# Kernel optimization log

Hardware: AMD Instinct MI355X
Metric: run time of the kernel (lower is better)

## Reference

```python
import jax, jax.numpy as jnp
from jax import lax
import numpy as np

D_MODEL = 1024
BATCH = 8
SEQ = 2048
DEPTH = 1
DEC_BATCH = 128
DEC_SEQ = 1
PAST_LEN = 8192
PAGE_SIZE = 128

MLA_HEADS = 8
MLA_NOPE = 64
MLA_ROPE = 32
MLA_VDIM = 64
MLA_Q_RANK = 256
MLA_KV_RANK = 128
MLA_SCALE = (MLA_NOPE + MLA_ROPE) ** -0.5
ROPE_THETA = 10000.0
Q_BLOCK = 128
GLA_HEADS = 4
GLA_DK = 64
GLA_DV = 128
GLA_GATE_RANK = 16
GLA_TAU = 16.0
GLA_CHUNK = 64

MLA_WIDTH = MLA_HEADS * MLA_VDIM
GLA_WIDTH = GLA_HEADS * GLA_DV
MIX_WIDTH = MLA_WIDTH + GLA_WIDTH
IN_SPLITS = (MLA_Q_RANK, MLA_KV_RANK, MLA_ROPE, MLA_WIDTH, GLA_HEADS * GLA_DK, GLA_HEADS * GLA_DK, GLA_WIDTH, GLA_GATE_RANK, GLA_WIDTH)
IN_WIDTH = MLA_Q_RANK + MLA_KV_RANK + MLA_ROPE + MLA_WIDTH + 2 * GLA_HEADS * GLA_DK + GLA_WIDTH + GLA_GATE_RANK + GLA_WIDTH
DEEPNORM_ALPHA = (2 * DEPTH) ** 0.25
DEEPNORM_BETA = (8 * DEPTH) ** -0.25
NORM_EPS = 1e-6


F32 = jnp.float32


def rms_norm(x, g):
    xf = x.astype(F32)
    y = xf * lax.rsqrt(jnp.mean(xf * xf, axis=-1, keepdims=True) + NORM_EPS)
    return (y * g.astype(F32)).astype(x.dtype)


def layer_norm(x, g, b):
    xf = x.astype(F32)
    mu = jnp.mean(xf, axis=-1, keepdims=True)
    var = jnp.mean(jnp.square(xf - mu), axis=-1, keepdims=True)
    y = (xf - mu) * lax.rsqrt(var + NORM_EPS)
    return (y * g.astype(F32) + b.astype(F32)).astype(x.dtype)


def rope_cos_sin(pos):
    inv = ROPE_THETA ** (-jnp.arange(0, MLA_ROPE, 2, dtype=F32) / MLA_ROPE)
    ang = pos.astype(F32)[:, None] * inv[None, :]
    return jnp.cos(ang), jnp.sin(ang)


def apply_rope(x, cos, sin):
    half = MLA_ROPE // 2
    xf = x.astype(F32)
    x1, x2 = xf[..., :half], xf[..., half:]
    return jnp.concatenate([x1 * cos - x2 * sin, x2 * cos + x1 * sin], axis=-1).astype(x.dtype)


def ada_modulation(c, w_ada, b_ada):
    mod = jax.nn.silu(c) @ w_ada + b_ada
    shift, scale, gate = jnp.split(mod, 3, axis=-1)
    return shift, scale, gate


def project(h, cos, sin, w_in, q_norm_g, w_uq, kv_norm_g, w_gate_up, b_gate):
    B, S = h.shape[0], h.shape[1]
    z = h @ w_in
    offs = [int(o) for o in np.cumsum(IN_SPLITS)[:-1]]
    cq, ckv, kr, g_mla, gq, gk, gv, glr, g_gla = jnp.split(z, offs, axis=-1)
    q = (rms_norm(cq, q_norm_g) @ w_uq).reshape(B, S, MLA_HEADS, MLA_NOPE + MLA_ROPE)
    q_nope = q[..., :MLA_NOPE]
    q_rope = apply_rope(q[..., MLA_NOPE:], cos[:, None, :], sin[:, None, :])
    ckv = rms_norm(ckv, kv_norm_g)
    kr = apply_rope(kr, cos, sin)
    gla_q = gq.reshape(B, S, GLA_HEADS, GLA_DK) * (GLA_DK ** -0.5)
    gla_k = gk.reshape(B, S, GLA_HEADS, GLA_DK)
    gla_v = gv.reshape(B, S, GLA_HEADS, GLA_DV)
    log_a = jax.nn.log_sigmoid((glr @ w_gate_up + b_gate).astype(F32)) / GLA_TAU
    log_a = log_a.reshape(B, S, GLA_HEADS, GLA_DK)
    return q_nope, q_rope, ckv, kr, g_mla, gla_q, gla_k, gla_v, log_a, g_gla


def mla_prompt(q_nope, q_rope, ckv, kr, w_uk, w_uv):
    B, S = q_nope.shape[0], q_nope.shape[1]
    k_nope = jnp.einsum('bsr,rhn->bshn', ckv, w_uk)
    v = jnp.einsum('bsr,rhv->bshv', ckv, w_uv)
    nb = S // Q_BLOCK
    qn_b = q_nope.reshape(B, nb, Q_BLOCK, MLA_HEADS, MLA_NOPE).transpose(1, 0, 2, 3, 4)
    qr_b = q_rope.reshape(B, nb, Q_BLOCK, MLA_HEADS, MLA_ROPE).transpose(1, 0, 2, 3, 4)
    key_pos = jnp.arange(S)

    def block(args):
        i, qn, qr = args
        s = jnp.einsum('bqhn,bkhn->bhqk', qn, k_nope) + jnp.einsum('bqhp,bkp->bhqk', qr, kr)
        s = s.astype(F32) * MLA_SCALE
        q_pos = i * Q_BLOCK + jnp.arange(Q_BLOCK)
        s = jnp.where(key_pos[None, :] <= q_pos[:, None], s, -jnp.inf)
        p = jax.nn.softmax(s, axis=-1).astype(v.dtype)
        return jnp.einsum('bhqk,bkhv->bqhv', p, v)

    o = lax.map(block, (jnp.arange(nb), qn_b, qr_b))
    return o.transpose(1, 0, 2, 3, 4).reshape(B, S, MLA_HEADS, MLA_VDIM)


def mla_sample(q_nope, q_rope, ckv_new, kr_new, cache_lat, cache_kr, page_table, w_uk, w_uv):
    Bd, Sd = q_nope.shape[0], q_nope.shape[1]
    lat_past = cache_lat[page_table].reshape(Bd, -1, MLA_KV_RANK)
    kr_past = cache_kr[page_table].reshape(Bd, -1, MLA_ROPE)
    q_lat = jnp.einsum('bshn,rhn->bshr', q_nope, w_uk)
    s_past = jnp.einsum('bshr,btr->bhst', q_lat, lat_past) + jnp.einsum('bshp,btp->bhst', q_rope, kr_past)
    s_new = jnp.einsum('bshr,btr->bhst', q_lat, ckv_new) + jnp.einsum('bshp,btp->bhst', q_rope, kr_new)
    causal = jnp.tril(jnp.ones((Sd, Sd), dtype=bool))
    s_new = jnp.where(causal, s_new.astype(F32), -jnp.inf)
    s = jnp.concatenate([s_past.astype(F32), s_new], axis=-1) * MLA_SCALE
    lat_all = jnp.concatenate([lat_past, ckv_new], axis=1)
    p = jax.nn.softmax(s, axis=-1).astype(lat_all.dtype)
    o_lat = jnp.einsum('bhst,btr->bshr', p, lat_all)
    return jnp.einsum('bshr,rhv->bshv', o_lat, w_uv)


def gla_chunked(q, k, v, log_a):
    B, S = q.shape[0], q.shape[1]
    nc = S // GLA_CHUNK

    def to_chunks(t):
        d = t.shape[-1]
        return t.astype(F32).reshape(B, nc, GLA_CHUNK, GLA_HEADS, d).transpose(1, 0, 3, 2, 4)

    xs = (to_chunks(q), to_chunks(k), to_chunks(v), to_chunks(log_a))
    causal = jnp.tril(jnp.ones((GLA_CHUNK, GLA_CHUNK), dtype=bool))

    def step(state, inp):
        qc, kc, vc, gc = inp
        b = jnp.cumsum(gc, axis=2)
        o_inter = jnp.einsum('bhcd,bhde->bhce', qc * jnp.exp(b), state)
        diff = b[:, :, :, None, :] - b[:, :, None, :, :]
        dec = jnp.exp(jnp.where(causal[None, None, :, :, None], diff, -jnp.inf))
        att = jnp.einsum('bhid,bhjd,bhijd->bhij', qc, kc, dec)
        o_intra = jnp.einsum('bhij,bhje->bhie', att, vc)
        b_last = b[:, :, -1:, :]
        new_state = jnp.exp(b_last[:, :, 0, :])[..., None] * state + jnp.einsum('bhcd,bhce->bhde', kc * jnp.exp(b_last - b), vc)
        return new_state, o_inter + o_intra

    s0 = jnp.zeros((B, GLA_HEADS, GLA_DK, GLA_DV), F32)
    s_fin, o = lax.scan(step, s0, xs)
    o = o.transpose(1, 0, 3, 2, 4).reshape(B, S, GLA_HEADS, GLA_DV)
    return o.astype(v.dtype), s_fin.astype(v.dtype)


def gla_recurrent(q, k, v, log_a, state0):
    xs = tuple(t.astype(F32).transpose(1, 0, 2, 3) for t in (q, k, v, log_a))

    def step(state, inp):
        qt, kt, vt, gt = inp
        state = jnp.exp(gt)[..., None] * state + kt[..., None] * vt[..., None, :]
        return state, jnp.einsum('bhd,bhde->bhe', qt, state)

    s_fin, o = lax.scan(step, state0.astype(F32), xs)
    return o.transpose(1, 0, 2, 3).astype(v.dtype), s_fin.astype(state0.dtype)


def finish(x, mla_o, gla_o, g_mla, g_gla, gla_norm_g, w_out, gate_c, ln_g, ln_b):
    B, S = x.shape[0], x.shape[1]
    mla = mla_o.reshape(B, S, MLA_WIDTH) * jax.nn.silu(g_mla)
    gla = rms_norm(gla_o, gla_norm_g).reshape(B, S, GLA_WIDTH) * jax.nn.silu(g_gla)
    sub = jnp.concatenate([mla, gla], axis=-1) @ w_out
    return layer_norm(DEEPNORM_ALPHA * x + gate_c[:, None, :] * sub, ln_g, ln_b)


def setup_inputs(seed: int = 0) -> dict:
    key = jax.random.key(seed)
    ks = jax.random.split(key, 24)
    n_pages = PAST_LEN // PAGE_SIZE
    n_used = DEC_BATCH * n_pages
    n_phys = n_used + max(1, n_used // 4)
    nrm = jax.random.normal
    page_table = jax.random.permutation(ks[0], n_phys)[:n_used].reshape(DEC_BATCH, n_pages).astype(jnp.int32)
    return {
        "x_prompt": nrm(ks[1], (BATCH, SEQ, D_MODEL), F32),
        "x_sample": nrm(ks[2], (DEC_BATCH, DEC_SEQ, D_MODEL), F32),
        "cache_kv_latent": nrm(ks[3], (DEPTH, n_phys, PAGE_SIZE, MLA_KV_RANK), F32),
        "cache_k_rope": nrm(ks[4], (DEPTH, n_phys, PAGE_SIZE, MLA_ROPE), F32),
        "state_gla": nrm(ks[5], (DEPTH, DEC_BATCH, GLA_HEADS, GLA_DK, GLA_DV), F32),
        "page_table": page_table,
        "c_prompt": nrm(ks[6], (BATCH, D_MODEL), F32),
        "c_sample": nrm(ks[7], (DEC_BATCH, D_MODEL), F32),
        "w_ada": nrm(ks[8], (DEPTH, D_MODEL, 3 * D_MODEL), F32) * (0.5 * D_MODEL ** -0.5),
        "b_ada": nrm(ks[9], (DEPTH, 3 * D_MODEL), F32) * 0.02,
        "w_in": nrm(ks[10], (DEPTH, D_MODEL, IN_WIDTH), F32) * D_MODEL ** -0.5,
        "q_norm_g": 1.0 + 0.01 * nrm(ks[11], (DEPTH, MLA_Q_RANK), F32),
        "w_uq": nrm(ks[12], (DEPTH, MLA_Q_RANK, MLA_HEADS * (MLA_NOPE + MLA_ROPE)), F32) * MLA_Q_RANK ** -0.5,
        "kv_norm_g": 1.0 + 0.01 * nrm(ks[13], (DEPTH, MLA_KV_RANK), F32),
        "w_uk": nrm(ks[14], (DEPTH, MLA_KV_RANK, MLA_HEADS, MLA_NOPE), F32) * MLA_KV_RANK ** -0.5,
        "w_uv": nrm(ks[15], (DEPTH, MLA_KV_RANK, MLA_HEADS, MLA_VDIM), F32) * MLA_KV_RANK ** -0.5,
        "w_gate_up": nrm(ks[16], (DEPTH, GLA_GATE_RANK, GLA_HEADS * GLA_DK), F32) * GLA_GATE_RANK ** -0.5,
        "b_gate": nrm(ks[17], (DEPTH, GLA_HEADS * GLA_DK), F32) * 0.02,
        "gla_norm_g": 1.0 + 0.01 * nrm(ks[18], (DEPTH, GLA_HEADS, GLA_DV), F32),
        "w_out": nrm(ks[19], (DEPTH, MIX_WIDTH, D_MODEL), F32) * (MIX_WIDTH ** -0.5 * DEEPNORM_BETA),
        "ln_g": 1.0 + 0.01 * nrm(ks[20], (DEPTH, D_MODEL), F32),
        "ln_b": 0.01 * nrm(ks[21], (DEPTH, D_MODEL), F32),
    }


def reference(x_prompt, x_sample, cache_kv_latent, cache_k_rope, state_gla, page_table, c_prompt, c_sample,
              w_ada, b_ada, w_in, q_norm_g, w_uq, kv_norm_g, w_uk, w_uv, w_gate_up, b_gate, gla_norm_g,
              w_out, ln_g, ln_b):
    cos_p, sin_p = rope_cos_sin(jnp.arange(x_prompt.shape[1], dtype=jnp.int32))
    past_len = page_table.shape[1] * PAGE_SIZE
    cos_s, sin_s = rope_cos_sin(past_len + jnp.arange(x_sample.shape[1], dtype=jnp.int32))
    xp, xs = x_prompt, x_sample
    lat_p, kr_p, st_p, lat_s, kr_s, st_s = [], [], [], [], [], []
    for l in range(DEPTH):
        shift, scale, gate = ada_modulation(c_prompt, w_ada[l], b_ada[l])
        h = xp * (1.0 + scale[:, None, :]) + shift[:, None, :]
        qn, qr, ckv, kr, g_mla, gq, gk, gv, la, g_gla = project(h, cos_p, sin_p, w_in[l], q_norm_g[l], w_uq[l], kv_norm_g[l], w_gate_up[l], b_gate[l])
        mla_o = mla_prompt(qn, qr, ckv, kr, w_uk[l], w_uv[l])
        gla_o, s_fin = gla_chunked(gq, gk, gv, la)
        xp = finish(xp, mla_o, gla_o, g_mla, g_gla, gla_norm_g[l], w_out[l], gate, ln_g[l], ln_b[l])
# ... rest of the reference not shown
```

## Files before the change

### kernel.hip

```cpp
#include <hip/hip_runtime.h>
#include <cstdint>
#include <cstdio>

typedef __bf16 bf16x8 __attribute__((ext_vector_type(8)));
typedef __bf16 bf16x4 __attribute__((ext_vector_type(4)));
typedef __bf16 bf16x2 __attribute__((ext_vector_type(2)));
typedef float f32x16 __attribute__((ext_vector_type(16)));
typedef float f32x4 __attribute__((ext_vector_type(4)));
typedef float f32x2 __attribute__((ext_vector_type(2)));
typedef unsigned u32x4 __attribute__((ext_vector_type(4)));
typedef unsigned u32x2 __attribute__((ext_vector_type(2)));

#define NTHR 512
#define N_LAUNCHES 1
#define REP_PH (-1)
#define LDS_BYTES 143360
#define LDS_BASE 256

constexpr int DM = 1024, SEQ = 2048, NB = 8, NTOK = 16384, NDEC = 128, RT = NTOK + NDEC;
constexpr int NPAGES = 64;
constexpr float NORM_EPS = 1e-6f;
constexpr float LOG2E = 1.4426950408889634f;
constexpr float QSCALE = 0.10206207261596577f * 1.4426950408889634f;
constexpr float DN_ALPHA = 1.189207115002721f;

constexpr size_t OUT_YP = 0;
constexpr size_t OUT_YS = OUT_YP + (size_t)NTOK * 1024;
constexpr size_t OUT_LATP = OUT_YS + (size_t)NDEC * 1024;
constexpr size_t OUT_KRP = OUT_LATP + (size_t)NTOK * 128;
constexpr size_t OUT_STP = OUT_KRP + (size_t)NTOK * 32;
constexpr size_t OUT_LATS = OUT_STP + (size_t)NB * 4 * 64 * 128;
constexpr size_t OUT_KRS = OUT_LATS + (size_t)NDEC * 128;
constexpr size_t OUT_STS = OUT_KRS + (size_t)NDEC * 32;
constexpr size_t OUT_END = OUT_STS + (size_t)NDEC * 4 * 64 * 128;

constexpr size_t al256(size_t x) { return (x + 255) & ~(size_t)255; }
constexpr size_t WS_CTL = 0;
constexpr size_t CTL_BYTES = 16384;
constexpr size_t WS_MOD = WS_CTL + CTL_BYTES;
constexpr size_t WS_ROPE = WS_MOD + al256((size_t)136 * 3072 * 4);
constexpr size_t WS_WINF = WS_ROPE + al256((size_t)2049 * 32 * 4);
constexpr size_t WS_WUQF = WS_WINF + (size_t)78 * 64 * 1024;
constexpr size_t WS_WKVF = WS_WUQF + (size_t)24 * 16 * 1024;
constexpr size_t WS_WOUTF = WS_WKVF + (size_t)32 * 8 * 1024;
constexpr size_t WS_WUKB = WS_WOUTF + (size_t)32 * 64 * 1024;
constexpr size_t WS_WUVT = WS_WUKB + (size_t)65536 * 2;
constexpr size_t WS_GM = WS_WUVT + (size_t)65536 * 2;
constexpr size_t WS_GQ = WS_GM + al256((size_t)RT * 512 * 2);
constexpr size_t WS_GK = WS_GQ + al256((size_t)RT * 256 * 2);
constexpr size_t WS_GV = WS_GK + al256((size_t)RT * 256 * 2);
constexpr size_t WS_GG = WS_GV + al256((size_t)RT * 512 * 2);
constexpr size_t WS_LAB = WS_GG + al256((size_t)RT * 512 * 2);
constexpr size_t WS_BT = WS_LAB + al256((size_t)RT * 256 * 4);
constexpr size_t WS_GKT = WS_BT + (size_t)NB * 4 * 64 * 2048 * 4;
constexpr size_t WS_GVT = WS_GKT + (size_t)NB * 4 * 64 * 2048 * 2;
constexpr size_t WS_Q = WS_GVT + (size_t)NB * 4 * 128 * 2048 * 2;
constexpr size_t WS_KN = WS_Q + (size_t)NB * 8 * 2048 * 96 * 2;
constexpr size_t WS_KR = WS_KN + (size_t)NB * 8 * 2048 * 64 * 2;
constexpr size_t WS_VT = WS_KR + (size_t)NB * 2048 * 32 * 2;
constexpr size_t WS_AO = WS_VT + (size_t)NB * 8 * 64 * 2048 * 2;
constexpr size_t WS_ST2 = WS_AO + (size_t)NTOK * 512 * 2;
constexpr size_t WS_BL = WS_ST2 + (size_t)NB * 4 * 32 * 128 * 64 * 2;
constexpr size_t WS_QLR = WS_BL + (size_t)NB * 4 * 32 * 64 * 4;
constexpr size_t WS_DPART = WS_QLR + al256((size_t)NDEC * 8 * 160 * 2);
constexpr size_t WS_GLAOS = WS_DPART + al256((size_t)NDEC * 4 * 8 * 132 * 4);
constexpr size_t WS_OLAT = WS_GLAOS + al256((size_t)NDEC * 4 * 128 * 4);
constexpr size_t WS_AS = WS_OLAT + al256((size_t)NDEC * 8 * 128 * 2);
constexpr size_t WS_STATS = WS_AS + (size_t)NDEC * 1024 * 2;
constexpr size_t WS_END = WS_STATS + (size_t)8 * NDEC * 2 * 4;

struct Params {
    const float* x_prompt; const float* x_sample; const float* cache_lat; const float* cache_kr; const float* state_gla;
    const int* page_table; const float* c_prompt; const float* c_sample;
    const float* w_ada; const float* b_ada; const float* w_in; const float* q_norm_g; const float* w_uq; const float* kv_norm_g;
    const float* w_uk; const float* w_uv; const float* w_gate_up; const float* b_gate; const float* gla_norm_g;
    const float* w_out; const float* ln_g; const float* ln_b;
    float* out; unsigned char* ws;
};

__device__ __forceinline__ f32x16 mfma32(bf16x8 a, bf16x8 b, f32x16 c) { return __builtin_amdgcn_mfma_f32_32x32x16_bf16(a, b, c, 0, 0, 0); }
__device__ __forceinline__ unsigned pk2(float lo, float hi) { bf16x2 v = {(__bf16)lo, (__bf16)hi}; return __builtin_bit_cast(unsigned, v); }
__device__ __forceinline__ u32x2 pk4(float a, float b, float c, float d) { u32x2 r; r.x = pk2(a, b); r.y = pk2(c, d); return r; }
__device__ __forceinline__ float bflo(unsigned u) { return __builtin_bit_cast(float, u << 16); }
__device__ __forceinline__ float bfhi(unsigned u) { return __builtin_bit_cast(float, u & 0xffff0000u); }
__device__ __forceinline__ float siluf(float x) { return x * __builtin_amdgcn_rcpf(1.f + __expf(-x)); }
__device__ __forceinline__ float ex2(float x) { return __builtin_amdgcn_exp2f(x); }
__device__ __forceinline__ float wave_sum(float v) {
#pragma unroll
    for (int o = 1; o < 64; o <<= 1) v += __shfl_xor(v, o);
    return v;
}
__device__ __forceinline__ bf16x8 cvt8(f32x4 a, f32x4 b) {
    bf16x8 r; r[0] = (__bf16)a[0]; r[1] = (__bf16)a[1]; r[2] = (__bf16)a[2]; r[3] = (__bf16)a[3]; r[4] = (__bf16)b[0]; r[5] = (__bf16)b[1]; r[6] = (__bf16)b[2]; r[7] = (__bf16)b[3]; return r;
}
__device__ __forceinline__ void unpack8(u32x4 u, float (&f)[8]) {
    f[0] = bflo(u.x); f[1] = bfhi(u.x); f[2] = bflo(u.y); f[3] = bfhi(u.y); f[4] = bflo(u.z); f[5] = bfhi(u.z); f[6] = bflo(u.w); f[7] = bfhi(u.w);
}
__device__ __forceinline__ int permpos(int s) { return (s & ~12) | ((s & 4) << 1) | ((s & 8) >> 1); }

#define XB_TMO      128
#define XB_XCNT(j)  (256  + 64 * (j))
#define XB_XSUB(j)  (1280 + 64 * (j))
#define XB_XGEN(j)  (2304 + 64 * (j))
#define XB_TOP      3328
#define XB_TOPGEN   3392
#define XCD_BAR_WORDS 3456
#define CW_Q2 3520
#define CW_Q3 3584
#define CW_SAMPLE 3648
#define CW_AS 3712
#define CW_COL 3776
#define XB_SPIN_CAP (1u << 22)
#define LAS __attribute__((address_space(3)))
__device__ __forceinline__ unsigned xb_ld(unsigned* p)              { return __hip_atomic_load(p, __ATOMIC_RELAXED, __HIP_MEMORY_SCOPE_AGENT); }
__device__ __forceinline__ unsigned xb_add(unsigned* p, unsigned v) { return __hip_atomic_fetch_add(p, v, __ATOMIC_RELAXED, __HIP_MEMORY_SCOPE_AGENT); }
__device__ __forceinline__ unsigned xb_xcc_id() { return (unsigned)__builtin_amdgcn_s_getreg((3 << 11) | 20) & 0xFu; }
#define XB_SPIN(cond, bar) do { unsigned _sp = 0; while (cond) { __builtin_amdgcn_s_sleep(1); \
    if ((++_sp & 255u) == 0u) { if (xb_ld(&(bar)[XB_TMO])) break; if (_sp > XB_SPIN_CAP) { atomicAdd(&(bar)[XB_TMO], 1u); break; } } } } while (0)
struct XcdBarrier { unsigned* bar; unsigned x; volatile LAS unsigned* st; };
__device__ __forceinline__ XcdBarrier xcd_barrier_post(unsigned* bar, volatile LAS unsigned* st) {
    XcdBarrier b; b.bar = bar; b.x = xb_xcc_id(); b.st = st;
    if (threadIdx.x == 0) (void)xb_add(&bar[XB_XCNT(b.x)], 1u);
    return b;
}
__device__ __forceinline__ void xcd_barrier_complete(unsigned* bar, unsigned x, unsigned& nloc, unsigned& nx) {
    const unsigned G = gridDim.x * gridDim.y * gridDim.z;
    unsigned sum, cnt, mine, sp = 0u;
    for (;;) {
        sum = 0u; cnt = 0u; mine = 0u;
#pragma unroll
        for (unsigned j = 0; j < 16; ++j) { const unsigned c = xb_ld(&bar[XB_XCNT(j)]); sum += c; cnt += (c > 0u) ? 1u : 0u; mine = (j == x) ? c : mine; }
        if (sum == G) break;
        __builtin_amdgcn_s_sleep(1);
        if ((++sp & 255u) == 0u) { if (xb_ld(&bar[XB_TMO])) break; if (sp > XB_SPIN_CAP) { atomicAdd(&bar[XB_TMO], 1u); break; } }
    }
    nloc = mine > 0u ? mine : 1u; nx = cnt > 0u ? cnt : 1u;
}
__device__ __forceinline__ void xcd_barrier(const XcdBarrier& b) {
    asm volatile("s_waitcnt vmcnt(0)" ::: "memory");
    __syncthreads();
    if (threadIdx.x == 0) {
        unsigned* bar = b.bar;
        __builtin_amdgcn_s_waitcnt(0);
        unsigned nloc = b.st[0], nx = b.st[1];
        if (nloc == 0u) { xcd_barrier_complete(bar, b.x, nloc, nx); b.st[0] = nloc; b.st[1] = nx; }
        const unsigned old = xb_add(&bar[XB_XSUB(b.x)], 1u);
        const unsigned gen = old / nloc;
        if (old + 1u == (gen + 1u) * nloc) {
            __builtin_amdgcn_fence(__ATOMIC_RELEASE, "agent");
            asm volatile("s_waitcnt vmcnt(0)" ::: "memory");
            const unsigned og = xb_add(&bar[XB_TOP], 1u);
            const unsigned tg = og / nx;
            if (og + 1u == (tg + 1u) * nx) xb_add(&bar[XB_TOPGEN], 1u);
            else XB_SPIN(xb_ld(&bar[XB_TOPGEN]) == tg, bar);
            __builtin_amdgcn_fence(__ATOMIC_ACQUIRE, "agent");
            xb_add(&bar[XB_XGEN(b.x)], 1u);
            asm volatile("s_waitcnt vmcnt(0)" ::: "memory");
        } else {
            XB_SPIN(xb_ld(&bar[XB_XGEN(b.x)]) == gen, bar);
            __builtin_amdgcn_fence(__ATOMIC_ACQUIRE, "agent");
            asm volatile("s_waitcnt vmcnt(0)" ::: "memory");
        }
    }
    __syncthreads();
}

template <int KS, bool SW>
__device__ __forceinline__ void gemm_2x2(const u32x4* __restrict__ wf, const unsigned char* xl, int xstride, int lane, f32x16 (&acc)[2][2]) {
    constexpr int PF = 8;
    static_assert(KS % PF == 0, "KS must be a multiple of the prefetch depth");
    const int l31 = lane & 31, hh = lane >> 5;
    const unsigned char* x0 = xl + l31 * xstride + hh * 16;
    const unsigned char* x1 = x0 + 32 * xstride;
    const u32x4* w0 = wf + lane;
    const u32x4* w1 = wf + KS * 64 + lane;
    u32x4 ra[PF], rb[PF];
#pragma unroll
    for (int u = 0; u < PF; ++u) { ra[u] = w0[u * 64]; rb[u] = w1[u * 64]; }
#pragma unroll 1
    for (int k0 = 0; k0 < KS; k0 += PF) {
#pragma unroll
        for (int u = 0; u < PF; ++u) {
            const int ks = k0 + u;
            const bf16x8 b0 = *(const bf16x8*)(x0 + ks * 32);
            const bf16x8 b1 = *(const bf16x8*)(x1 + ks * 32);
            const bf16x8 a0 = __builtin_bit_cast(bf16x8, ra[u]);
            const bf16x8 a1 = __builtin_bit_cast(bf16x8, rb[u]);
            if (KS > PF) { ra[u] = w0[(ks + PF) * 64]; rb[u] = w1[(ks + PF) * 64]; }
            __builtin_amdgcn_sched_barrier(0);
            if (SW) {
                acc[0][0] = mfma32(a0, b0, acc[0][0]); acc[0][1] = mfma32(a0, b1, acc[0][1]);
                acc[1][0] = mfma32(a1, b0, acc[1][0]); acc[1][1] = mfma32(a1, b1, acc[1][1]);
            } else {
                acc[0][0] = mfma32(b0, a0, acc[0][0]); acc[0][1] = mfma32(b1, a0, acc[0][1]);
                acc[1][0] = mfma32(b0, a1, acc[1][0]); acc[1][1] = mfma32(b1, a1, acc[1][1]);
            }
            __builtin_amdgcn_sched_barrier(0);
        }
    }
}
constexpr int GPF = 8;
template <int KS, bool SW>
__device__ __forceinline__ void gemm_2x2_stream(const u32x4* __restrict__ wf, const u32x4* __restrict__ wfn, bool fill, const unsigned char* xl, int xstride, int lane,
                                                f32x16 (&acc)[2][2], u32x4 (&ra)[GPF], u32x4 (&rb)[GPF]) {
    static_assert(KS % GPF == 0 && KS >= 2 * GPF, "KS must be a multiple of (and larger than) the prefetch depth");
    const int l31 = lane & 31, hh = lane >> 5;
    const unsigned char* x0 = xl + l31 * xstride + hh * 16;
    const unsigned char* x1 = x0 + 32 * xstride;
    const u32x4* w0 = wf + lane;
    const u32x4* w1 = wf + KS * 64 + lane;
    if (fill) {
#pragma unroll
        for (int u = 0; u < GPF; ++u) { ra[u] = w0[u * 64]; rb[u] = w1[u * 64]; }
    }
    bf16x8 b0 = *(const bf16x8*)(x0), b1 = *(const bf16x8*)(x1);
#pragma unroll 1
    for (int k0 = 0; k0 < KS; k0 += GPF) {
        const bool last = (k0 + GPF >= KS);
        const u32x4* n0 = last ? (wfn + lane) : (w0 + (k0 + GPF) * 64);
        const u32x4* n1 = last ? (wfn + KS * 64 + lane) : (w1 + (k0 + GPF) * 64);
#pragma unroll
        for (int u = 0; u < GPF; ++u) {
            const int ks = k0 + u;
            const bf16x8 nb0 = *(const bf16x8*)(x0 + (ks + 1) * 32);
            const bf16x8 nb1 = *(const bf16x8*)(x1 + (ks + 1) * 32);
            const bf16x8 a0 = __builtin_bit_cast(bf16x8, ra[u]);
            const bf16x8 a1 = __builtin_bit_cast(bf16x8, rb[u]);
            ra[u] = n0[u * 64]; rb[u] = n1[u * 64];
            __builtin_amdgcn_sched_barrier(0);
            if (SW) {
                acc[0][0] = mfma32(a0, b0, acc[0][0]); acc[0][1] = mfma32(a0, b1, acc[0][1]);
                acc[1][0] = mfma32(a1, b0, acc[1][0]); acc[1][1] = mfma32(a1, b1, acc[1][1]);
            } else {
                acc[0][0] = mfma32(b0, a0, acc[0][0]); acc[0][1] = mfma32(b1, a0, acc[0][1]);
                acc[1][0] = mfma32(b0, a1, acc[1][0]); acc[1][1] = mfma32(b1, a1, acc[1][1]);
            }
            __builtin_amdgcn_sched_barrier(0);
            b0 = nb0; b1 = nb1;
        }
    }
}
__device__ __forceinline__ void zero_acc(f32x16 (&acc)[2][2]) {
#pragma unroll
    for (int a = 0; a < 2; ++a)
#pragma unroll
        for (int b = 0; b < 2; ++b)
#pragma unroll
            for (int r = 0; r < 16; ++r) acc[a][b][r] = 0.f;
}
template <int MODE>
__device__ __forceinline__ void store_nat(const f32x16 (&acc)[2][2], __bf16* dst, int ld, int col0, int lane) {
    const int l31 = lane & 31, hh = lane >> 5;
#pragma unroll
    for (int nt = 0; nt < 2; ++nt)
#pragma unroll
        for (int mt = 0; mt < 2; ++mt)
#pragma unroll
            for (int g = 0; g < 4; ++g) {
                float v[4];
#pragma unroll
                for (int i = 0; i < 4; ++i) {
                    float t = acc[nt][mt][4 * g + i];
                    if (MODE == 1) t = siluf(t);
                    if (MODE == 2) t *= 0.125f;
                    if (MODE == 3) t *= QSCALE;
                    v[i] = t;
                }
                *(u32x2*)(dst + (size_t)(32 * mt + l31) * ld + col0 + 32 * nt + 8 * g + 4 * hh) = pk4(v[0], v[1], v[2], v[3]);
            }
}
__device__ __forceinline__ void store_tr(const f32x16 (&acc)[2][2], __bf16* dst, int group, int NT, int rowtile0, int s0, int lane) {
#pragma unroll
    for (int nt = 0; nt < 2; ++nt)
#pragma unroll
        for (int mt = 0; mt < 2; ++mt)
#pragma unroll
            for (int g = 0; g < 4; ++g) {
                const int k16 = (s0 >> 4) + 2 * mt + (g >> 1);
                *(u32x2*)(dst + ((((size_t)group * 128 + k16) * NT + rowtile0 + nt) * 64 + lane) * 8 + 4 * (g & 1)) =
                    pk4(acc[nt][mt][4 * g], acc[nt][mt][4 * g + 1], acc[nt][mt][4 * g + 2], acc[nt][mt][4 * g + 3]);
            }
}

__device__ __forceinline__ int win_col(int np) {
    if (np < 384) return np;
    if (np < 896) return 416 + (np - 384);
    if (np < 1152) return 928 + (np - 896);
    if (np < 1408) return 1184 + (np - 1152);
    if (np < 1920) return 1440 + (np - 1408);
    if (np < 2432) return 1968 + (np - 1920);
    if (np < 2464) return 384 + (np - 2432);
    if (np < 2480) return 1952 + (np - 2464);
    return -1;
}
__device__ void p0_mod_item(const Params& p, int item, unsigned char* lds) {
    int tid = threadIdx.x; asm volatile("" : "+v"(tid));
    const int lane = tid & 63, w = tid >> 6, l31 = lane & 31, hh = lane >> 5;
    const int n0 = item * 32;
    float* mod = (float*)(p.ws + WS_MOD);
    f32x16 acc[5];
#pragma unroll
    for (int m = 0; m < 5; ++m)
#pragma unroll
        for (int r = 0; r < 16; ++r) acc[m][r] = 0.f;
    float aN[8]; f32x4 c0N[5], c1N[5];
    const float* cp[5];
#pragma unroll
    for (int m = 0; m < 5; ++m) { const int row = min(32 * m + l31, 135); cp[m] = (row < 8) ? (p.c_prompt + (size_t)row * 1024) : (p.c_sample + (size_t)(row - 8) * 1024); }
#define MOD_LOAD(k8_) do { const int k0_ = 16 * (8 * w + (k8_)) + 8 * hh; \
        _Pragma("unroll") for (int j = 0; j < 8; ++j) aN[j] = p.w_ada[(size_t)(k0_ + j) * 3072 + n0 + l31]; \
        _Pragma("unroll") for (int m = 0; m < 5; ++m) { c0N[m] = *(const f32x4*)(cp[m] + k0_); c1N[m] = *(const f32x4*)(cp[m] + k0_ + 4); } } while (0)
    MOD_LOAD(0);
#pragma unroll 1
    for (int k8 = 0; k8 < 8; ++k8) {
        float aC[8]; f32x4 c0C[5], c1C[5];
#pragma unroll
        for (int j = 0; j < 8; ++j) aC[j] = aN[j];
#pragma unroll
        for (int m = 0; m < 5; ++m) { c0C[m] = c0N[m]; c1C[m] = c1N[m]; }
        MOD_LOAD(k8 < 7 ? k8 + 1 : 7);
        __builtin_amdgcn_sched_barrier(0);
        bf16x8 a;
#pragma unroll
        for (int j = 0; j < 8; ++j) a[j] = (__bf16)aC[j];
#pragma unroll
        for (int m = 0; m < 5; ++m) {
            bf16x8 bq;
            const bool live = (32 * m + l31) < 136;
#pragma unroll
            for (int j = 0; j < 4; ++j) { bq[j] = (__bf16)(live ? siluf(c0C[m][j]) : 0.f); bq[4 + j] = (__bf16)(live ? siluf(c1C[m][j]) : 0.f); }
            acc[m] = mfma32(a, bq, acc[m]);
        }
        __builtin_amdgcn_sched_barrier(0);
    }
#undef MOD_LOAD
    float* red = (float*)(lds + LDS_BASE);
#pragma unroll
    for (int m = 0; m < 5; ++m) {
#pragma unroll
        for (int r = 0; r < 16; ++r) red[(w * 16 + r) * 64 + lane] = acc[m][r];
        __syncthreads();
#pragma unroll
        for (int q = 0; q < 2; ++q) {
            const int o = tid + 512 * q, r = o >> 6, ln = o & 63;
            float s = 0.f;
#pragma unroll
            for (int ww = 0; ww < 8; ++ww) s += red[(ww * 16 + r) * 64 + ln];
            const int n = n0 + (r & 3) + 8 * (r >> 2) + 4 * (ln >> 5), row = 32 * m + (ln & 31);
            if (row < 136) mod[(size_t)row * 3072 + n] = s + p.b_ada[n];
        }
        __syncthreads();
    }
}
__device__ void p0_convert(const Params& p) {
    int tid0 = threadIdx.x; asm volatile("" : "+v"(tid0));
    const int nmod = (gridDim.x > 128) ? 96 : 0;
    if ((int)blockIdx.x < nmod) return;
    const int gt = ((int)blockIdx.x - nmod) * NTHR + tid0, GT = ((int)gridDim.x - nmod) * NTHR;
    u32x4* winf = (u32x4*)(p.ws + WS_WINF);
    for (int idx = gt; idx < 78 * 64 * 64; idx += GT) {
        const int lane = idx & 63, fk = idx >> 6, ks = fk & 63, nt = fk >> 6;
        const int col = win_col(nt * 32 + (lane & 31)), k0 = ks * 16 + 8 * (lane >> 5);
        float v[8];
#pragma unroll
        for (int j = 0; j < 8; ++j) v[j] = (col >= 0) ? p.w_in[(size_t)(k0 + j) * 2480 + col] : 0.f;
        u32x4 o; o.x = pk2(v[0], v[1]); o.y = pk2(v[2], v[3]); o.z = pk2(v[4], v[5]); o.w = pk2(v[6], v[7]);
        winf[idx] = o;
    }
    u32x4* wuqf = (u32x4*)(p.ws + WS_WUQF);
    for (int idx = gt; idx < 24 * 16 * 64; idx += GT) {
        const int lane = idx & 63, fk = idx >> 6, ks = fk & 15, nt = fk >> 4;
        const int n = nt * 32 + (lane & 31), k0 = ks * 16 + 8 * (lane >> 5);
        float v[8];
#pragma unroll
        for (int j = 0; j < 8; ++j) v[j] = p.w_uq[(size_t)(k0 + j) * 768 + n];
        u32x4 o; o.x = pk2(v[0], v[1]); o.y = pk2(v[2], v[3]); o.z = pk2(v[4], v[5]); o.w = pk2(v[6], v[7]);
        wuqf[idx] = o;
    }
    u32x4* wkvf = (u32x4*)(p.ws + WS_WKVF);
    for (int idx = gt; idx < 32 * 8 * 64; idx += GT) {
        const int lane = idx & 63, fk = idx >> 6, ks = fk & 7, nt = fk >> 3;
        const int n = nt * 32 + (lane & 31), k0 = ks * 16 + 8 * (lane >> 5);
        float v[8];
#pragma unroll
        for (int j = 0; j < 8; ++j) v[j] = (n < 512) ? p.w_uk[(size_t)(k0 + j) * 512 + n] : p.w_uv[(size_t)(k0 + j) * 512 + (n - 512)];
        u32x4 o; o.x = pk2(v[0], v[1]); o.y = pk2(v[2], v[3]); o.z = pk2(v[4], v[5]); o.w = pk2(v[6], v[7]);
        wkvf[idx] = o;
    }
    u32x4* woutf = (u32x4*)(p.ws + WS_WOUTF);
    for (int idx = gt; idx < 32 * 64 * 64; idx += GT) {
        const int lane = idx & 63, fk = idx >> 6, ks = fk & 63, nt = fk >> 6;
        const int n = nt * 32 + (lane & 31), k0 = ks * 16 + 8 * (lane >> 5);
        float v[8];
#pragma unroll
        for (int j = 0; j < 8; ++j) v[j] = p.w_out[(size_t)(k0 + j) * 1024 + n];
        u32x4 o; o.x = pk2(v[0], v[1]); o.y = pk2(v[2], v[3]); o.z = pk2(v[4], v[5]); o.w = pk2(v[6], v[7]);
        woutf[idx] = o;
    }
    __bf16* wukb = (__bf16*)(p.ws + WS_WUKB);
    __bf16* wuvt = (__bf16*)(p.ws + WS_WUVT);
    for (int idx = gt; idx < 65536; idx += GT) {
        wukb[idx] = (__bf16)p.w_uk[idx];
        const int r = idx & 127, v = (idx >> 7) & 63, h = idx >> 13;
        wuvt[idx] = (__bf16)p.w_uv[(size_t)r * 512 + h * 64 + v];
    }
    float* rope = (float*)(p.ws + WS_ROPE);
    for (int idx = gt; idx < 2049 * 16; idx += GT) {
        const int pi = idx >> 4, i = idx & 15;
        const float pos = (pi == 2048) ? 8192.f : (float)pi;
        const float inv = __builtin_amdgcn_exp2f(-(float)(2 * i) * (13.287712379549449f / 32.f));
        const double rev = (double)(pos * inv) * 0.15915494309189535;
        const float fr = (float)(rev - floor(rev));
        const float s = __builtin_amdgcn_sinf(fr), c = __builtin_amdgcn_cosf(fr);
        rope[pi * 32 + i] = c; rope[pi * 32 + 16 + i] = s;
// ... 812 lines not shown
            asm volatile("" :: "v"(xtouch));
        }
        f32x4 gt[2][4];
#pragma unroll
        for (int nt = 0; nt < 2; ++nt)
#pragma unroll
            for (int g = 0; g < 4; ++g) gt[nt][g] = *(const f32x4*)(gb0 + 512 * q + 32 * nt + 8 * g);
#pragma unroll
        for (int g = 0; g < 4; ++g) xv[1][g] = *(const f32x4*)(xb0 + 512 * q + 32 + 8 * g);
        __builtin_amdgcn_sched_barrier(0);
#pragma unroll
        for (int nt = 0; nt < 2; ++nt)
#pragma unroll
            for (int g = 0; g < 4; ++g)
#pragma unroll
                for (int i = 0; i < 4; ++i) {
                    const float v = DN_ALPHA * xv[nt][g][i] + gt[nt][g][i] * acc[nt][4 * g + i];
                    vacc[q][nt][4 * g + i] = v;
                    s1 += v; s2 = fmaf(v, v, s2);
                }
        __builtin_amdgcn_sched_barrier(0);
    }
    float* LNP = (float*)(lds + LDS_BASE + 64 * XS);
    s1 += __shfl_xor(s1, 32); s2 += __shfl_xor(s2, 32);
    __syncthreads();
    if (hh == 0) { LNP[(w * 32 + l31) * 2] = s1; LNP[(w * 32 + l31) * 2 + 1] = s2; }
    __syncthreads();
    float mean, rstd;
    {
        float a = 0.f, bq = 0.f;
#pragma unroll
        for (int ww = 0; ww < 8; ++ww) { a += LNP[(ww * 32 + l31) * 2]; bq += LNP[(ww * 32 + l31) * 2 + 1]; }
        mean = a * (1.f / 1024.f);
        const float var = fmaxf(bq * (1.f / 1024.f) - mean * mean, 0.f);
        rstd = rsqrtf(var + NORM_EPS);
    }
    const float* lgb = p.ln_g + 64 * w + 4 * hh;
    const float* lbb = p.ln_b + 64 * w + 4 * hh;
#pragma unroll
    for (int q = 0; q < 2; ++q) {
        f32x4 lg[2][4], lb[2][4];
#pragma unroll
        for (int nt = 0; nt < 2; ++nt)
#pragma unroll
            for (int g = 0; g < 4; ++g) {
                const int off = 512 * q + 32 * nt + 8 * g;
                lg[nt][g] = *(const f32x4*)(lgb + off); lb[nt][g] = *(const f32x4*)(lbb + off);
            }
        __builtin_amdgcn_sched_barrier(0);
#pragma unroll
        for (int nt = 0; nt < 2; ++nt)
#pragma unroll
            for (int g = 0; g < 4; ++g) {
                const int off = 512 * q + 32 * nt + 8 * g;
                f32x4 y;
#pragma unroll
                for (int i = 0; i < 4; ++i) y[i] = (vacc[q][nt][4 * g + i] - mean) * rstd * lg[nt][g][i] + lb[nt][g][i];
                *(f32x4*)(yb0 + off) = y;
            }
        __builtin_amdgcn_sched_barrier(0);
    }
    __syncthreads();
}


__device__ void p3s_arows(const Params& p, int k, unsigned char* lds) {
    int tid = threadIdx.x; asm volatile("" : "+v"(tid));
    const int lane = tid & 63, w = tid >> 6, l31 = lane & 31, hh = lane >> 5;
    const int r0 = 8 * k, h = w;
    const __bf16* QLR = (const __bf16*)(p.ws + WS_QLR);
    const float* DP = (const float*)(p.ws + WS_DPART);
    const float* lat_s = p.out + OUT_LATS;
    const float* kr_s = p.out + OUT_KRS;
    const __bf16* GM = (const __bf16*)(p.ws + WS_GM);
    const __bf16* GG = (const __bf16*)(p.ws + WS_GG);
    __bf16* AS = (__bf16*)(p.ws + WS_AS);
    unsigned char* OL = lds + LDS_BASE + w * 2304;
#pragma unroll 1
    for (int q0 = 0; q0 < 8; q0 += 4) {
        float qa[4], qb[4], qc[4], la[4], lb2[4], kc[4], mi[4][4], li[4][4];
        f32x2 ln[4], ov[4][4];
#pragma unroll
        for (int u = 0; u < 4; ++u) {
            const int bs = r0 + q0 + u;
            const __bf16* ql = QLR + ((size_t)bs * 8 + h) * 160;
            qa[u] = (float)ql[lane]; qb[u] = (float)ql[64 + lane]; qc[u] = (float)ql[128 + (lane & 31)];
            la[u] = lat_s[(size_t)bs * 128 + lane]; lb2[u] = lat_s[(size_t)bs * 128 + 64 + lane]; kc[u] = kr_s[(size_t)bs * 32 + (lane & 31)];
            ln[u] = *(const f32x2*)(lat_s + (size_t)bs * 128 + 2 * lane);
#pragma unroll
            for (int sp = 0; sp < 4; ++sp) {
                const float* d = DP + ((size_t)(bs * 4 + sp) * 8 + h) * 132;
                mi[u][sp] = d[0]; li[u][sp] = d[1]; ov[u][sp] = *(const f32x2*)(d + 4 + 2 * lane);
            }
        }
        __builtin_amdgcn_sched_barrier(0);
#pragma unroll
        for (int u = 0; u < 4; ++u) {
            float part = qa[u] * la[u] + qb[u] * lb2[u];
            if (lane < 32) part += qc[u] * kc[u];
            const float sn = wave_sum(part);
            float M = sn;
#pragma unroll
            for (int sp = 0; sp < 4; ++sp) M = fmaxf(M, mi[u][sp]);
            const float wn = ex2(sn - M);
            float L = wn, o0 = wn * ln[u][0], o1 = wn * ln[u][1];
#pragma unroll
            for (int sp = 0; sp < 4; ++sp) {
                const float wt = ex2(mi[u][sp] - M);
                L = fmaf(wt, li[u][sp], L); o0 = fmaf(wt, ov[u][sp][0], o0); o1 = fmaf(wt, ov[u][sp][1], o1);
            }
            const float inv = __builtin_amdgcn_rcpf(L);
            *(unsigned*)(OL + (q0 + u) * 288 + 4 * lane) = pk2(o0 * inv, o1 * inv);
        }
    }
    asm volatile("s_waitcnt lgkmcnt(0)" ::: "memory");
    {
        const __bf16* wuvt = (const __bf16*)(p.ws + WS_WUVT);
        f32x16 mo[2];
#pragma unroll
        for (int vt = 0; vt < 2; ++vt)
#pragma unroll
            for (int r = 0; r < 16; ++r) mo[vt][r] = 0.f;
        bf16x8 ob[8], wa[2][8];
        const int tk = (l31 < 8) ? l31 : 7;
#pragma unroll
        for (int ks = 0; ks < 8; ++ks) {
            ob[ks] = *(const bf16x8*)(OL + tk * 288 + (16 * ks + 8 * hh) * 2);
            wa[0][ks] = *(const bf16x8*)(wuvt + ((size_t)h * 64 + l31) * 128 + 16 * ks + 8 * hh);
            wa[1][ks] = *(const bf16x8*)(wuvt + ((size_t)h * 64 + 32 + l31) * 128 + 16 * ks + 8 * hh);
        }
        __builtin_amdgcn_sched_barrier(0);
#pragma unroll
        for (int ks = 0; ks < 8; ++ks)
#pragma unroll
            for (int vt = 0; vt < 2; ++vt) mo[vt] = mfma32(wa[vt][ks], ob[ks], mo[vt]);
        if (l31 < 8) {
#pragma unroll
            for (int vt = 0; vt < 2; ++vt)
#pragma unroll
                for (int g = 0; g < 4; ++g) {
                    const int v = 32 * vt + 8 * g + 4 * hh;
                    const u32x2 gm = *(const u32x2*)(GM + (size_t)(NTOK + r0 + l31) * 512 + h * 64 + v);
                    *(u32x2*)(AS + (size_t)(r0 + l31) * 1024 + h * 64 + v) =
                        pk4(mo[vt][4 * g] * bflo(gm.x), mo[vt][4 * g + 1] * bfhi(gm.x), mo[vt][4 * g + 2] * bflo(gm.y), mo[vt][4 * g + 3] * bfhi(gm.y));
                }
        }
    }
    {
        const float* GLAOS = (const float*)(p.ws + WS_GLAOS);
        f32x2 ov[4], gn[4]; unsigned gg[4];
#pragma unroll
        for (int u = 0; u < 4; ++u) {
            const int pr = w * 4 + u, t = pr >> 2, hg = pr & 3, bs = r0 + t;
            ov[u] = *(const f32x2*)(GLAOS + ((size_t)bs * 4 + hg) * 128 + 2 * lane);
            gn[u] = *(const f32x2*)(p.gla_norm_g + hg * 128 + 2 * lane);
            gg[u] = *(const unsigned*)(GG + (size_t)(NTOK + bs) * 512 + hg * 128 + 2 * lane);
        }
        __builtin_amdgcn_sched_barrier(0);
#pragma unroll
        for (int u = 0; u < 4; ++u) {
            const int pr = w * 4 + u, t = pr >> 2, hg = pr & 3, bs = r0 + t;
            const float ss = wave_sum(ov[u][0] * ov[u][0] + ov[u][1] * ov[u][1]);
            const float inv = rsqrtf(ss * (1.f / 128.f) + NORM_EPS);
            *(unsigned*)(AS + (size_t)bs * 1024 + 512 + hg * 128 + 2 * lane) = pk2(ov[u][0] * inv * gn[u][0] * bflo(gg[u]), ov[u][1] * inv * gn[u][1] * bfhi(gg[u]));
        }
    }
    __syncthreads();
}
__device__ void p3s_cols(const Params& p, int k, unsigned char* lds) {
    int tid = threadIdx.x; asm volatile("" : "+v"(tid));
    const int lane = tid & 63, w = tid >> 6, l31 = lane & 31, hh = lane >> 5;
    const int nt = w >> 1, mt = w & 1;
    unsigned char* A = lds + LDS_BASE;
    const __bf16* AS = (const __bf16*)(p.ws + WS_AS);
    const u32x4* woutf = (const u32x4*)(p.ws + WS_WOUTF);
    const float* mod = (const float*)(p.ws + WS_MOD);
    float* ST = (float*)(lds + LDS_BASE + 64 * XS);
    float* STATS = (float*)(p.ws + WS_STATS);
#pragma unroll 1
    for (int pass = 0; pass < 2; ++pass) {
        {
            u32x4 t[16];
#pragma unroll
            for (int i = 0; i < 16; ++i) { const int idx = i * NTHR + tid, row = idx >> 7, ch = idx & 127; t[i] = *(const u32x4*)(AS + (size_t)(64 * pass + row) * 1024 + 8 * ch); }
            __builtin_amdgcn_sched_barrier(0);
#pragma unroll
            for (int i = 0; i < 16; ++i) { const int idx = i * NTHR + tid, row = idx >> 7, ch = idx & 127; *(u32x4*)(A + row * XS + ch * 16) = t[i]; }
        }
        __syncthreads();
        f32x16 acc;
#pragma unroll
        for (int r = 0; r < 16; ++r) acc[r] = 0.f;
        const int row = 64 * pass + 32 * mt + l31;
        const int ncol = 128 * k + 32 * nt + 4 * hh;
        f32x4 xv[4], gt[4];
#pragma unroll
        for (int g = 0; g < 4; ++g) { xv[g] = *(const f32x4*)(p.x_sample + (size_t)row * 1024 + ncol + 8 * g); gt[g] = *(const f32x4*)(mod + (size_t)(8 + row) * 3072 + 2048 + ncol + 8 * g); }
        {
            const unsigned char* x0 = A + (32 * mt + l31) * XS + hh * 16;
            const u32x4* w0 = woutf + (size_t)(4 * k + nt) * 64 * 64 + lane;
            u32x4 ra[8];
#pragma unroll
            for (int u = 0; u < 8; ++u) ra[u] = w0[u * 64];
#pragma unroll 1
            for (int k0 = 0; k0 < 64; k0 += 8) {
#pragma unroll
                for (int u = 0; u < 8; ++u) {
                    const int ks = k0 + u;
                    const bf16x8 b0 = *(const bf16x8*)(x0 + ks * 32);
                    const bf16x8 a0 = __builtin_bit_cast(bf16x8, ra[u]);
                    ra[u] = w0[(ks + 8) * 64];
                    __builtin_amdgcn_sched_barrier(0);
                    acc = mfma32(a0, b0, acc);
                    __builtin_amdgcn_sched_barrier(0);
                }
            }
        }
        float s1 = 0.f, s2 = 0.f;
        float* yb = p.out + OUT_YS + (size_t)row * 1024 + ncol;
#pragma unroll
        for (int g = 0; g < 4; ++g) {
            f32x4 v;
#pragma unroll
            for (int i = 0; i < 4; ++i) { v[i] = DN_ALPHA * xv[g][i] + gt[g][i] * acc[4 * g + i]; s1 += v[i]; s2 = fmaf(v[i], v[i], s2); }
            *(f32x4*)(yb + 8 * g) = v;
        }
        s1 += __shfl_xor(s1, 32); s2 += __shfl_xor(s2, 32);
        if (hh == 0) { ST[(w * 32 + l31) * 2] = s1; ST[(w * 32 + l31) * 2 + 1] = s2; }
        __syncthreads();
        if (tid < 64) {
            const int m2 = tid >> 5, tk = tid & 31;
            float a = 0.f, bq = 0.f;
#pragma unroll
            for (int n2 = 0; n2 < 4; ++n2) { a += ST[((2 * n2 + m2) * 32 + tk) * 2]; bq += ST[((2 * n2 + m2) * 32 + tk) * 2 + 1]; }
            STATS[((size_t)k * NDEC + 64 * pass + tid) * 2] = a; STATS[((size_t)k * NDEC + 64 * pass + tid) * 2 + 1] = bq;
        }
        __syncthreads();
    }
}
__device__ void p3s_ln(const Params& p, int k, unsigned char* lds) {
    int tid = threadIdx.x; asm volatile("" : "+v"(tid));
    const int row = 32 * k + (tid >> 4), c0 = (tid & 15) * 64;
    const float* STATS = (const float*)(p.ws + WS_STATS);
    float a = 0.f, bq = 0.f;
#pragma unroll
    for (int j = 0; j < 8; ++j) { a += STATS[((size_t)j * NDEC + row) * 2]; bq += STATS[((size_t)j * NDEC + row) * 2 + 1]; }
    const float mean = a * (1.f / 1024.f);
    const float rstd = rsqrtf(fmaxf(bq * (1.f / 1024.f) - mean * mean, 0.f) + NORM_EPS);
    float* y = p.out + OUT_YS + (size_t)row * 1024 + c0;
    f32x4 v[16];
#pragma unroll
    for (int i = 0; i < 16; ++i) v[i] = *(const f32x4*)(y + 4 * i);
    __builtin_amdgcn_sched_barrier(0);
#pragma unroll
    for (int i = 0; i < 16; ++i) {
        const f32x4 lg = *(const f32x4*)(p.ln_g + c0 + 4 * i), lb = *(const f32x4*)(p.ln_b + c0 + 4 * i);
        f32x4 o;
#pragma unroll
        for (int e = 0; e < 4; ++e) o[e] = (v[i][e] - mean) * rstd * lg[e] + lb[e];
        *(f32x4*)(y + 4 * i) = o;
    }
}

__device__ __forceinline__ int q_next(unsigned* cnt, unsigned char* lds) {
    volatile LAS unsigned* slot = (volatile LAS unsigned*)(lds + 16);
    __syncthreads();
    if (threadIdx.x == 0) *slot = __hip_atomic_fetch_add(cnt, 1u, __ATOMIC_RELAXED, __HIP_MEMORY_SCOPE_AGENT);
    __syncthreads();
    return (int)*slot;
}
__device__ __forceinline__ void signal_done(unsigned* cnt) {
    asm volatile("s_waitcnt vmcnt(0)" ::: "memory");
    __syncthreads();
    if (threadIdx.x == 0) {
        __builtin_amdgcn_fence(__ATOMIC_RELEASE, "agent");
        asm volatile("s_waitcnt vmcnt(0)" ::: "memory");
        (void)__hip_atomic_fetch_add(cnt, 1u, __ATOMIC_RELAXED, __HIP_MEMORY_SCOPE_AGENT);
    }
}
__device__ __forceinline__ void wait_count(unsigned* bar, unsigned* cnt, unsigned want) {
    if (threadIdx.x == 0) {
        XB_SPIN(xb_ld(cnt) < want, bar);
        __builtin_amdgcn_fence(__ATOMIC_ACQUIRE, "agent");
        asm volatile("s_waitcnt vmcnt(0)" ::: "memory");
    }
    __syncthreads();
}

__global__ void __launch_bounds__(NTHR) fwd_mega(Params p, int ph_lo, int ph_hi, int use_bar) {
    extern __shared__ __attribute__((aligned(16))) unsigned char lds[];
    const int tid = threadIdx.x;
    if (use_bar) {
        if (tid == 0) { *(u32x4*)lds = (u32x4){0u, 0u, 0u, 0u}; }
        __syncthreads();
        (void)xcd_barrier_post((unsigned*)(p.ws + WS_CTL), (volatile LAS unsigned*)lds);
    }
    const int G = gridDim.x, bid = blockIdx.x;
    unsigned* ctl = (unsigned*)(p.ws + WS_CTL);
    for (int ph = ph_lo; ph < ph_hi; ++ph) {
        for (int rep = 0; rep < ((ph == REP_PH) ? 2 : 1); ++rep) {
        if (ph == 0) {
            for (int item = bid; item < 96; item += G) p0_mod_item(p, item, lds);
            p0_convert(p);
        } else if (ph == 1 || ph == 2) {
            bool sample_ok = false;
            int local = 0;
            for (;;) {
                int kind, a0, a1;
                if (ph == 1) { a0 = bid + local * G; ++local; if (a0 >= 256) break; kind = 0; a1 = 0; }
                else {
                    const int i = q_next(ctl + CW_Q2 + 16 * rep, lds);
                    if (i >= 1194) break;
                    if (i < 2) { kind = 0; a0 = 256 + i; a1 = 1; }
                    else if (i < 10) { kind = 0; a0 = 256 + ((i - 2) >> 2); a1 = 2 + ((i - 2) & 3); }
                    else if (i < 42) { kind = 1; a0 = i - 10; a1 = 0; }
                    else if (i < 234) { kind = 2; a0 = (i - 42) & 63; a1 = 7 - ((i - 42) >> 6); }
                    else if (i < 362) { kind = 3; a0 = i - 234; a1 = 0; }
                    else { const int g = (i - 362) / 13, r = (i - 362) - 13 * g;
                        const int na = (r > 2) + (r > 4) + (r > 7) + (r > 9);
                        if (r == 2 || r == 4 || r == 7 || r == 9 || r == 12) { const int ai = 5 * g + na; kind = 2; a0 = ai & 63; a1 = 4 - (ai >> 6); }
                        else { const int d = 8 * g + (r - na); kind = 4; a0 = d >> 2; a1 = d & 3; } }
                }
                if (kind >= 3 && !sample_ok) { wait_count(ctl, ctl + CW_SAMPLE, 10u * (rep + 1)); sample_ok = true; }
                if (kind == 0) { p1_stripe(p, a0, a1, lds); if (ph == 2) signal_done(ctl + CW_SAMPLE); }
                else if (kind == 1) p2_scan(p, a0);
                else if (kind == 2) p2_attn(p, a0, a1, lds);
                else if (kind == 3) p2_glarec(p, a0, lds);
                else p2_decode(p, a0, a1, lds);
            }
        } else {
            for (;;) {
                const int qi = q_next(ctl + CW_Q3 + 16 * rep, lds);
                if (qi >= 540) break;
                if (qi < 16) { p3s_arows(p, qi, lds); signal_done(ctl + CW_AS); }
                else if (qi < 272) p3_stripe(p, qi - 16, lds);
                else if (qi < 280) { wait_count(ctl, ctl + CW_AS, 16u * (rep + 1)); p3s_cols(p, qi - 272, lds); signal_done(ctl + CW_COL); }
                else if (qi < 536) p3_stripe(p, qi - 280 + 256, lds);
                else { wait_count(ctl, ctl + CW_COL, 8u * (rep + 1)); p3s_ln(p, qi - 536, lds); }
            }
        }
        }
        if (use_bar && ph + 1 < ph_hi) {
            XcdBarrier xb; xb.bar = (unsigned*)(p.ws + WS_CTL); xb.x = xb_xcc_id(); xb.st = (volatile LAS unsigned*)lds;
            xcd_barrier(xb);
        }
    }
}


extern "C" void kernel_launch(void* const* d_in, const int* in_sizes, int n_in, void* d_out, int out_size, void* d_ws, size_t ws_size, hipStream_t stream) {
    static int grid = 0;
    if (grid == 0) {
        if (n_in != 22 || (size_t)out_size != OUT_END || ws_size < WS_END) { fprintf(stderr, "kernel_launch: unexpected shapes (n_in %d out %d ws %zu)\n", n_in, out_size, ws_size); grid = -1; return; }
        int dev = 0, cus = 0, per_cu = 0;
        if (hipGetDevice(&dev) != hipSuccess || hipDeviceGetAttribute(&cus, hipDeviceAttributeMultiprocessorCount, dev) != hipSuccess) { grid = -1; return; }
        if (hipFuncSetAttribute((const void*)fwd_mega, hipFuncAttributeMaxDynamicSharedMemorySize, LDS_BYTES) != hipSuccess) { fprintf(stderr, "kernel_launch: hipFuncSetAttribute failed\n"); grid = -1; return; }
        if (hipOccupancyMaxActiveBlocksPerMultiprocessor(&per_cu, (const void*)fwd_mega, NTHR, LDS_BYTES) != hipSuccess || per_cu < 1) { fprintf(stderr, "kernel_launch: occupancy query says %d\n", per_cu); grid = -1; return; }
        (void)hipGetLastError();
        grid = cus;
    }
    if (grid < 0) return;
    Params p{};
    p.x_prompt = (const float*)d_in[0]; p.x_sample = (const float*)d_in[1]; p.cache_lat = (const float*)d_in[2]; p.cache_kr = (const float*)d_in[3];
    p.state_gla = (const float*)d_in[4]; p.page_table = (const int*)d_in[5]; p.c_prompt = (const float*)d_in[6]; p.c_sample = (const float*)d_in[7];
    p.w_ada = (const float*)d_in[8]; p.b_ada = (const float*)d_in[9]; p.w_in = (const float*)d_in[10]; p.q_norm_g = (const float*)d_in[11];
    p.w_uq = (const float*)d_in[12]; p.kv_norm_g = (const float*)d_in[13]; p.w_uk = (const float*)d_in[14]; p.w_uv = (const float*)d_in[15];
    p.w_gate_up = (const float*)d_in[16]; p.b_gate = (const float*)d_in[17]; p.gla_norm_g = (const float*)d_in[18]; p.w_out = (const float*)d_in[19];
    p.ln_g = (const float*)d_in[20]; p.ln_b = (const float*)d_in[21];
    p.out = (float*)d_out; p.ws = (unsigned char*)d_ws;
    if (hipMemsetAsync((char*)d_ws + WS_CTL, 0, CTL_BYTES, stream) != hipSuccess) { fprintf(stderr, "kernel_launch: memset failed\n"); return; }
#if N_LAUNCHES == 1
    hipLaunchKernelGGL(fwd_mega, dim3(grid), dim3(NTHR), LDS_BYTES, stream, p, 0, 4, 1);
#else
    for (int ph = 0; ph < 4; ++ph) hipLaunchKernelGGL(fwd_mega, dim3(grid), dim3(NTHR), LDS_BYTES, stream, p, ph, ph + 1, 0);
#endif
    const hipError_t le = hipPeekAtLastError();
    if (le != hipSuccess) fprintf(stderr, "kernel_launch: launch failed: %s\n", hipGetErrorName(le));
}
```

Baseline: 583.2 us.

## Merge projection and attention phases with per-batch dataflow counters instead of grid barrier

Phases 1 and 2 are fused into one phase. Projection stripes now signal per-batch completion counters (batch 0 and batches 1-7), and attention and scan items wait only on the counter for their own batch, so the grid-wide barrier between projection and attention can be removed. The work queue is split into several typed sub-queues. A configurable set of CUs prioritizes decode and recurrent items, while the other CUs start with scans and prefill attention. This aims to remove barrier idle time and overlap phases, at the cost of more complex scheduling and a risk of deadlock if the counter targets are wrong.

```diff
diff --git a/kernel.hip b/kernel.hip
--- a/kernel.hip
+++ b/kernel.hip
@@ -14,6 +14,9 @@
 #define NTHR 512
 #define N_LAUNCHES 1
 #define REP_PH (-1)
+#ifndef ND_CU8
+#define ND_CU8 12
+#endif
 #define LDS_BYTES 143360
 #define LDS_BASE 256
 
@@ -110,6 +113,8 @@
 #define CW_SAMPLE 3648
 #define CW_AS 3712
 #define CW_COL 3776
+#define CW_B0 3840
+#define CW_B17 3904
 #define XB_SPIN_CAP (1u << 22)
 #define LAS __attribute__((address_space(3)))
 __device__ __forceinline__ unsigned xb_ld(unsigned* p)              { return __hip_atomic_load(p, __ATOMIC_RELAXED, __HIP_MEMORY_SCOPE_AGENT); }
@@ -1528,32 +1533,45 @@
         if (ph == 0) {
             for (int item = bid; item < 96; item += G) p0_mod_item(p, item, lds);
             p0_convert(p);
-        } else if (ph == 1 || ph == 2) {
-            bool sample_ok = false;
-            int local = 0;
+        } else if (ph == 1) {
+            const bool isD = (bid >> 3) < ND_CU8;
+            bool sample_ok = false, b17_ok = false, b0_ok = false;
+            bool exG = false, exA = false, exB = false, exF = false, exD = false, exE = false;
+            unsigned* qc = ctl + CW_Q2 + 32 * rep;
+            int stage = (bid < 10) ? 0 : 1, local = 0;
             for (;;) {
                 int kind, a0, a1;
-                if (ph == 1) { a0 = bid + local * G; ++local; if (a0 >= 256) break; kind = 0; a1 = 0; }
+                if (stage == 0) { kind = 0; if (bid < 2) { a0 = 256 + bid; a1 = 1; } else { a0 = 256 + ((bid - 2) >> 2); a1 = 2 + ((bid - 2) & 3); } }
+                else if (stage == 1) { a0 = bid + local * G; ++local; kind = 0; a1 = 0; if (a0 >= 256) { stage = 2; continue; } }
                 else {
-                    const int i = q_next(ctl + CW_Q2 + 16 * rep, lds);
-                    if (i >= 1194) break;
-                    if (i < 2) { kind = 0; a0 = 256 + i; a1 = 1; }
-                    else if (i < 10) { kind = 0; a0 = 256 + ((i - 2) >> 2); a1 = 2 + ((i - 2) & 3); }
-                    else if (i < 42) { kind = 1; a0 = i - 10; a1 = 0; }
-                    else if (i < 234) { kind = 2; a0 = (i - 42) & 63; a1 = 7 - ((i - 42) >> 6); }
-                    else if (i < 362) { kind = 3; a0 = i - 234; a1 = 0; }
-                    else { const int g = (i - 362) / 13, r = (i - 362) - 13 * g;
-                        const int na = (r > 2) + (r > 4) + (r > 7) + (r > 9);
-                        if (r == 2 || r == 4 || r == 7 || r == 9 || r == 12) { const int ai = 5 * g + na; kind = 2; a0 = ai & 63; a1 = 4 - (ai >> 6); }
-                        else { const int d = 8 * g + (r - na); kind = 4; a0 = d >> 2; a1 = d & 3; } }
+                    int q;
+                    if (isD) { if (!exD) q = 4; else if (!exA) q = 1; else if (!exF) q = 3; else if (!exB) q = 2; else if (!exG) q = 0; else if (!exE) q = 5; else break; }
+                    else { if (!exG) q = 0; else if (!exA) q = 1; else if (!exB) q = 2; else if (!exF) q = 3; else if (!exD) q = 4; else if (!exE) q = 5; else break; }
+                    const int i = q_next(qc + 4 * q, lds);
+                    a1 = 0;
+                    if (q == 0) { if (i >= 28) { exG = true; continue; } kind = 1; a0 = i + 4; }
+                    else if (q == 1) { if (i >= 168) { exA = true; continue; } const int qd = i / 56; kind = 2; a0 = 8 + (i - 56 * qd); a1 = 7 - qd; }
+                    else if (q == 2) { if (i >= 68) { exB = true; continue; } if (i < 4) { kind = 1; a0 = i; } else { kind = 2; a0 = (i - 4) & 7; a1 = 7 - ((i - 4) >> 3); } }
+                    else if (q == 3) { if (i >= 168) { exF = true; continue; } const int qd = i / 56; kind = 2; a0 = 8 + (i - 56 * qd); a1 = 4 - qd; }
+                    else if (q == 4) { if (i >= 640) { exD = true; continue; } if (i < 128) { kind = 3; a0 = i; } else { kind = 4; a0 = (i - 128) >> 2; a1 = (i - 128) & 3; } }
+                    else { if (i >= 112) { exE = true; continue; } const int qd = i / 56; kind = 2; a0 = 8 + (i - 56 * qd); a1 = 1 - qd; }
                 }
                 if (kind >= 3 && !sample_ok) { wait_count(ctl, ctl + CW_SAMPLE, 10u * (rep + 1)); sample_ok = true; }
-                if (kind == 0) { p1_stripe(p, a0, a1, lds); if (ph == 2) signal_done(ctl + CW_SAMPLE); }
+                if (kind == 1 || kind == 2) {
+                    const int b = (kind == 1) ? (a0 >> 2) : (a0 >> 3);
+                    if (b == 0) { if (!b0_ok) { wait_count(ctl, ctl + CW_B0, 32u * (rep + 1)); b0_ok = true; } }
+                    else if (!b17_ok) { wait_count(ctl, ctl + CW_B17, 224u * (rep + 1)); b17_ok = true; }
+                }
+                if (kind == 0) {
+                    p1_stripe(p, a0, a1, lds);
+                    if (stage == 0) { signal_done(ctl + CW_SAMPLE); stage = 1; } else signal_done((a0 >> 5) == 0 ? ctl + CW_B0 : ctl + CW_B17);
+                }
                 else if (kind == 1) p2_scan(p, a0);
                 else if (kind == 2) p2_attn(p, a0, a1, lds);
                 else if (kind == 3) p2_glarec(p, a0, lds);
                 else p2_decode(p, a0, a1, lds);
             }
+        } else if (ph == 2) {
         } else {
             for (;;) {
                 const int qi = q_next(ctl + CW_Q3 + 16 * rep, lds);
@@ -1566,7 +1584,7 @@
             }
         }
         }
-        if (use_bar && ph + 1 < ph_hi) {
+        if (use_bar && ph + 1 < ph_hi && ph != 1) {
             XcdBarrier xb; xb.bar = (unsigned*)(p.ws + WS_CTL); xb.x = xb_xcc_id(); xb.st = (volatile LAS unsigned*)lds;
             xcd_barrier(xb);
         }
```

Result: no change. 580.7 us (-0.4%).
